# Optimization experiments

Hardware: AMD Instinct MI355X
Metric: run time of the kernel (lower is better)

The kernel has to match this reference:

```python
import math
import jax
import jax.numpy as jnp
from jax import lax
import numpy as np

D_MODEL = 2048
BATCH = 2
SEQ = 16384
DEPTH = 2

HEAD_DIM = 64
NSA_HEADS = 16
NSA_KV_HEADS = 2
NSA_HPG = NSA_HEADS // NSA_KV_HEADS
CMP_LEN = 32
CMP_STRIDE = 16
CMP_HIDDEN = 128
SLC_BLOCK = 64
N_SELECT = 16
NSA_WINDOW = 512
FORCE_BONUS = 1e4
SWA_HEADS = 16
SWA_KV_HEADS = 2
SWA_HPG = SWA_HEADS // SWA_KV_HEADS
SWA_WINDOW = 128
REL_BUCKETS = 32
REL_EXACT = 16
REL_MAX_DIST = 2048
PEER_HEADS = 8
PEER_NKEYS = 128
PEER_EXPERTS = PEER_NKEYS * PEER_NKEYS
PEER_QDIM = 256
PEER_TOPK = 16
PEER_CHUNK = 128

Q_BLOCK = 128
NEG = -1e30
RMS_EPS = 1e-6
NSA_Q_W = NSA_HEADS * HEAD_DIM
NSA_KV_W = NSA_KV_HEADS * HEAD_DIM
NSA_GATE_W = NSA_HEADS * 3
SWA_Q_W = SWA_HEADS * HEAD_DIM
SWA_KV_W = SWA_KV_HEADS * HEAD_DIM
MIX_WIDTH = NSA_Q_W + SWA_Q_W
PROJ_SPLITS = (NSA_Q_W, NSA_KV_W, NSA_KV_W, NSA_KV_W, NSA_KV_W, NSA_KV_W, NSA_KV_W, NSA_GATE_W, SWA_Q_W, SWA_KV_W, SWA_KV_W)
PROJ_WIDTH = sum(PROJ_SPLITS)
SLC_OFFSETS = (-1, 0, 1, 2, 3)
SLC_WEIGHTS = (1.0, 2.0, 2.0, 2.0, 1.0)


def rmsnorm(x, g):
    xf = x.astype(jnp.float32)
    y = xf * lax.rsqrt(jnp.mean(xf * xf, axis=-1, keepdims=True) + RMS_EPS)
    return (y * g.astype(jnp.float32)).astype(x.dtype)


def rel_bucket(dist):
    d = jnp.maximum(dist, 0)
    n_log = REL_BUCKETS - REL_EXACT
    large = REL_EXACT + (jnp.log(jnp.maximum(d, 1).astype(jnp.float32) / REL_EXACT)
                         / math.log(REL_MAX_DIST / REL_EXACT) * n_log).astype(jnp.int32)
    large = jnp.minimum(large, REL_BUCKETS - 1)
    return jnp.where(d < REL_EXACT, d, large)


def masked_softmax(logits, valid):
    p = jax.nn.softmax(jnp.where(valid, logits, NEG), axis=-1)
    return jnp.where(valid, p, 0.0)


def compress(k, pos, w1, w2):
    B, S, G, Dh = k.shape
    chunks = k.reshape(B, S // CMP_STRIDE, CMP_STRIDE, G, Dh)
    blocks = jnp.concatenate([chunks[:, :-1], chunks[:, 1:]], axis=2)
    blocks = blocks + pos[None, None, :, None, :]
    flat = jnp.moveaxis(blocks, 3, 2).reshape(B, blocks.shape[1], G, CMP_LEN * Dh)
    return jax.nn.gelu(flat @ w1) @ w2


def hybrid_mixer(xn, w_in, cmp_pos_k, cmp_w1_k, cmp_w2_k, cmp_pos_v, cmp_w1_v, cmp_w2_v,
                 sinks, rel_bias, w_out):
    B, S, _ = xn.shape
    f32 = jnp.float32
    GA, GB = NSA_KV_HEADS, SWA_KV_HEADS
    NS = S // SLC_BLOCK
    n_sel = min(N_SELECT, NS)
    scale = HEAD_DIM ** -0.5
    offs = [int(c) for c in np.cumsum(PROJ_SPLITS)[:-1]]
    (q_a, kc, vc, ks, vs, kw, vw, gate_a, q_b, k_b, v_b) = jnp.split(xn @ w_in, offs, axis=-1)

    q_a = q_a.reshape(B, S, GA, NSA_HPG, HEAD_DIM)
    q_b = q_b.reshape(B, S, GB, SWA_HPG, HEAD_DIM)
    gate_a = jax.nn.sigmoid(gate_a).reshape(B, S, GA, NSA_HPG, 3)
    kc_c = compress(kc.reshape(B, S, GA, HEAD_DIM), cmp_pos_k, cmp_w1_k, cmp_w2_k)
    vc_c = compress(vc.reshape(B, S, GA, HEAD_DIM), cmp_pos_v, cmp_w1_v, cmp_w2_v)
    n_cmp = kc_c.shape[1]
    cmp_end = jnp.arange(n_cmp) * CMP_STRIDE + CMP_LEN - 1
    ks_blk = ks.reshape(B, NS, SLC_BLOCK, GA, HEAD_DIM).transpose(0, 3, 1, 2, 4)
    vs_blk = vs.reshape(B, NS, SLC_BLOCK, GA, HEAD_DIM).transpose(0, 3, 1, 2, 4)
    pad_a = ((0, 0), (NSA_WINDOW, 0), (0, 0), (0, 0))
    kw_pad = jnp.pad(kw.reshape(B, S, GA, HEAD_DIM), pad_a)
    vw_pad = jnp.pad(vw.reshape(B, S, GA, HEAD_DIM), pad_a)
    pad_b = ((0, 0), (SWA_WINDOW, 0), (0, 0), (0, 0))
    kb_pad = jnp.pad(k_b.reshape(B, S, GB, HEAD_DIM), pad_b)
    vb_pad = jnp.pad(v_b.reshape(B, S, GB, HEAD_DIM), pad_b)

    bias_a = rel_bias[:, :NSA_HEADS].reshape(REL_BUCKETS, GA, NSA_HPG).astype(f32)
    bias_b = rel_bias[:, NSA_HEADS:].reshape(REL_BUCKETS, GB, SWA_HPG).astype(f32)
    sink = sinks.astype(f32).reshape(1, GB, SWA_HPG, 1, 1)
    b_idx = jnp.arange(B)[:, None, None, None]
    g_idx = jnp.arange(GA)[None, :, None, None]
    blk_ids = jnp.arange(NS)
    slc_tok = jnp.arange(SLC_BLOCK)

    def token_bias(table, dist):
        return table[rel_bucket(dist)].transpose(2, 3, 0, 1)

    def query_block(i):
        q0 = i * Q_BLOCK
        pos_q = q0 + jnp.arange(Q_BLOCK)
        qa = lax.dynamic_slice_in_dim(q_a, q0, Q_BLOCK, axis=1)
        dt = qa.dtype

        dist_c = pos_q[:, None] - cmp_end[None, :]
        lg_c = jnp.einsum('bqghd,bcgd->bghqc', qa, kc_c, preferred_element_type=f32) * scale
        p_cmp = masked_softmax(lg_c + token_bias(bias_a, dist_c), dist_c >= 0)
        o_cmp = jnp.einsum('bghqc,bcgd->bqghd', p_cmp.astype(dt), vc_c)

        imp = jnp.pad(p_cmp.sum(axis=2), ((0, 0), (0, 0), (0, 0), (1, 1)))
        imp_s = jnp.zeros(imp.shape[:-1] + (NS,), f32)
        for r, w in zip(SLC_OFFSETS, SLC_WEIGHTS):
            imp_s = imp_s + w * imp[..., r + 1: r + 2 + 4 * (NS - 1): 4]
        cb = pos_q[:, None] // SLC_BLOCK
        j = blk_ids[None, :]
        forced = (j == 0) | (j == cb) | (j == cb - 1)
        score = jnp.where(j > cb, NEG, imp_s + jnp.where(forced, FORCE_BONUS, 0.0))
        _, sel = lax.top_k(score, n_sel)
        ks_g = ks_blk[b_idx, g_idx, sel].reshape(B, GA, Q_BLOCK, n_sel * SLC_BLOCK, HEAD_DIM)
        vs_g = vs_blk[b_idx, g_idx, sel].reshape(B, GA, Q_BLOCK, n_sel * SLC_BLOCK, HEAD_DIM)
        kpos = (sel[..., None] * SLC_BLOCK + slc_tok).reshape(B, GA, Q_BLOCK, n_sel * SLC_BLOCK)
        dist_s = pos_q[:, None] - kpos
        bias_s = jnp.moveaxis(bias_a[rel_bucket(dist_s), g_idx], -1, 2)
        lg_s = jnp.einsum('bqghd,bgqkd->bghqk', qa, ks_g, preferred_element_type=f32) * scale
        p_s = masked_softmax(lg_s + bias_s, (dist_s >= 0)[:, :, None])
        o_slc = jnp.einsum('bghqk,bgqkd->bqghd', p_s.astype(dt), vs_g)

        La = Q_BLOCK + NSA_WINDOW
        kwin = lax.dynamic_slice_in_dim(kw_pad, q0, La, axis=1)
        vwin = lax.dynamic_slice_in_dim(vw_pad, q0, La, axis=1)
        kpos_w = q0 - NSA_WINDOW + jnp.arange(La)
        dist_w = pos_q[:, None] - kpos_w[None, :]
        valid_w = (dist_w >= 0) & (dist_w < NSA_WINDOW) & (kpos_w[None, :] >= 0)
        lg_w = jnp.einsum('bqghd,blgd->bghql', qa, kwin, preferred_element_type=f32) * scale
        p_w = masked_softmax(lg_w + token_bias(bias_a, dist_w), valid_w)
        o_win = jnp.einsum('bghql,blgd->bqghd', p_w.astype(dt), vwin)

        g = lax.dynamic_slice_in_dim(gate_a, q0, Q_BLOCK, axis=1)
        o_a = g[..., 0:1] * o_cmp + g[..., 1:2] * o_slc + g[..., 2:3] * o_win

        qb = lax.dynamic_slice_in_dim(q_b, q0, Q_BLOCK, axis=1)
        Lb = Q_BLOCK + SWA_WINDOW
        kbw = lax.dynamic_slice_in_dim(kb_pad, q0, Lb, axis=1)
        vbw = lax.dynamic_slice_in_dim(vb_pad, q0, Lb, axis=1)
        kpos_b = q0 - SWA_WINDOW + jnp.arange(Lb)
        dist_b = pos_q[:, None] - kpos_b[None, :]
        valid_b = (dist_b >= 0) & (dist_b < SWA_WINDOW) & (kpos_b[None, :] >= 0)
        lg_b = jnp.einsum('bqghd,blgd->bghql', qb, kbw, preferred_element_type=f32) * scale
        lg_b = jnp.where(valid_b, lg_b + token_bias(bias_b, dist_b), NEG)
        m = jnp.maximum(lg_b.max(axis=-1, keepdims=True), sink)
        e = jnp.exp(lg_b - m)
        p_b = e / (e.sum(axis=-1, keepdims=True) + jnp.exp(sink - m))
        o_b = jnp.einsum('bghql,blgd->bqghd', p_b.astype(dt), vbw)

        return jnp.concatenate([o_a.reshape(B, Q_BLOCK, NSA_Q_W),
                                o_b.reshape(B, Q_BLOCK, SWA_Q_W)], axis=-1)

    out = lax.map(query_block, jnp.arange(S // Q_BLOCK))
    out = out.transpose(1, 0, 2, 3).reshape(B, S, MIX_WIDTH)
    return out @ w_out


def peer(xn, wq, subkeys, u, v):
    B, S, D = xn.shape
    T = B * S
    xt = xn.reshape(T, D)
    q = (xt @ wq).reshape(T, PEER_HEADS, 2, PEER_QDIM // 2).astype(jnp.float32)
    s1 = jnp.einsum('thd,nd->thn', q[:, :, 0], subkeys[0].astype(jnp.float32))
    s2 = jnp.einsum('thd,nd->thn', q[:, :, 1], subkeys[1].astype(jnp.float32))
    v1, i1 = lax.top_k(s1, PEER_TOPK)
    v2, i2 = lax.top_k(s2, PEER_TOPK)
    cand = (v1[..., :, None] + v2[..., None, :]).reshape(T, PEER_HEADS, PEER_TOPK * PEER_TOPK)
    sc, ci = lax.top_k(cand, PEER_TOPK)
    e1 = jnp.take_along_axis(i1, ci // PEER_TOPK, axis=-1)
    e2 = jnp.take_along_axis(i2, ci % PEER_TOPK, axis=-1)
    idx = e1 * PEER_NKEYS + e2
    gate = jax.nn.softmax(sc, axis=-1).astype(xn.dtype)
    n_ch = T // PEER_CHUNK

    def chunk(args):
        xc, ic, gc = args
        h = jax.nn.gelu(jnp.einsum('cd,chkd->chk', xc, u[ic]))
        return jnp.einsum('chk,chkd->cd', gc * h, v[ic])

    out = lax.map(chunk, (xt.reshape(n_ch, PEER_CHUNK, D),
                          idx.reshape(n_ch, PEER_CHUNK, PEER_HEADS, PEER_TOPK),
                          gate.reshape(n_ch, PEER_CHUNK, PEER_HEADS, PEER_TOPK)))
    return out.reshape(B, S, D)


def setup_inputs(seed: int = 0) -> dict:
    key = jax.random.key(seed)
    ks = jax.random.split(key, 18)

    def nrm(k, shape, s):
        return jax.random.normal(k, shape, jnp.float32) * s

    return {
        'x': nrm(ks[0], (BATCH, SEQ, D_MODEL), 1.0),
        'attn_norm': 1.0 + nrm(ks[1], (DEPTH, D_MODEL), 0.02),
        'w_in': nrm(ks[2], (DEPTH, D_MODEL, PROJ_WIDTH), D_MODEL ** -0.5),
        'cmp_pos_k': nrm(ks[3], (DEPTH, CMP_LEN, HEAD_DIM), 0.1),
        'cmp_w1_k': nrm(ks[4], (DEPTH, CMP_LEN * HEAD_DIM, CMP_HIDDEN), (CMP_LEN * HEAD_DIM) ** -0.5),
        'cmp_w2_k': nrm(ks[5], (DEPTH, CMP_HIDDEN, HEAD_DIM), CMP_HIDDEN ** -0.5),
        'cmp_pos_v': nrm(ks[6], (DEPTH, CMP_LEN, HEAD_DIM), 0.1),
        'cmp_w1_v': nrm(ks[7], (DEPTH, CMP_LEN * HEAD_DIM, CMP_HIDDEN), (CMP_LEN * HEAD_DIM) ** -0.5),
        'cmp_w2_v': nrm(ks[8], (DEPTH, CMP_HIDDEN, HEAD_DIM), CMP_HIDDEN ** -0.5),
        'sinks': nrm(ks[9], (DEPTH, SWA_HEADS), 0.5),
        'w_out': nrm(ks[10], (DEPTH, MIX_WIDTH, D_MODEL), MIX_WIDTH ** -0.5),
        'ffn_norm': 1.0 + nrm(ks[11], (DEPTH, D_MODEL), 0.02),
        'peer_wq': nrm(ks[12], (DEPTH, D_MODEL, PEER_HEADS * PEER_QDIM), D_MODEL ** -0.5),
# ... rest of the reference not shown
```

## Files before the change

kernel.hip:

```cpp
#include <hip/hip_runtime.h>
#include <cstdio>
#include <cstdint>
__device__ __forceinline__ int opaque_tid() { int t = threadIdx.x; asm volatile("" : "+v"(t)); return t; }
namespace pg8 {
#define PG8_LAS __attribute__((address_space(3)))
typedef unsigned short bf16_t;
typedef short bf16x8 __attribute__((ext_vector_type(8)));
typedef float f32x4 __attribute__((ext_vector_type(4)));
typedef unsigned u32x4 __attribute__((ext_vector_type(4)));
constexpr int BM = 256, BK = 64, HALF = 128, HTB = HALF * BK * 2  , STAGE_BYTES = 8 * HTB, NXCD = 8, WGM = 8;

__host__ __device__ __forceinline__ int lds_byte(int r, int c) { const int st = (r >> 4) * 2 + (c >> 5), rr = r & 15, cc = c & 31, ob = rr * 64 + cc * 2; return st * 1024 + (ob ^ (((ob >> 9) & 1) << 5)); }
__host__ __device__ __forceinline__ void stage_rc(int b, int& R, int& C) { const int st = b / 1024, sb = b % 1024, swz = sb ^ (((sb >> 9) & 1) << 5); R = (st >> 1) * 16 + swz / 64; C = (st & 1) * 32 + (swz % 64) / 2; }
__host__ __device__ __forceinline__ int perm32(int rho) { const int n = rho >> 4, i = rho & 15; return 8 * (i >> 2) + 4 * n + (i & 3); }

struct Unit { int pm, pn; };
struct Gemm { const bf16_t* A; const bf16_t* Bt; int M, N, K; };

struct StaticOrder {
    int nM, nN, nwg, G, c;
    __host__ __device__ void init(int M, int N, int G_, int c_) { nM = M / BM; nN = N / BM; nwg = nM * nN; G = G_; c = c_; }
    __host__ __device__ bool next(int i, Unit& u) const {
        const long L = (long)i * G + c; if (L >= nwg) return false;
        int wgid = (int)L; { const int q = nwg / NXCD, r = nwg % NXCD, xcd = wgid % NXCD, off = wgid / NXCD; wgid = (xcd < r ? xcd * (q + 1) : r * (q + 1) + (xcd - r) * q) + off; }
// ... 153 lines not shown
#undef PG8_LDA
#undef PG8_LDB
#undef PG8_MMA
#undef PG8_WAIT_V
#undef PG8_WAIT_L
#undef PG8_BAR
#undef PG8_SCHED
}
}

#include <hip/hip_cooperative_groups.h>
namespace cg = cooperative_groups;

#define DI __device__ __forceinline__
#define LAS __attribute__((address_space(3)))
typedef unsigned short bf16_t;
typedef short bf16x8 __attribute__((ext_vector_type(8)));
typedef float f32x4 __attribute__((ext_vector_type(4)));
typedef float f32x2 __attribute__((ext_vector_type(2)));
typedef float f32x16 __attribute__((ext_vector_type(16)));
typedef unsigned u32x4 __attribute__((ext_vector_type(4)));
typedef unsigned u32x2 __attribute__((ext_vector_type(2)));
typedef __bf16 bf16v2 __attribute__((ext_vector_type(2)));

#define MFMA32(a, b, c) __builtin_amdgcn_mfma_f32_32x32x16_bf16((a), (b), (c), 0, 0, 0)
#define MFMA16(a, b, c) __builtin_amdgcn_mfma_f32_16x16x32_bf16((a), (b), (c), 0, 0, 0)
#define LDS_WAIT() asm volatile("s_waitcnt lgkmcnt(0)" ::: "memory")

constexpr int NB = 2, S = 16384, D = 2048, M = NB * S, NLAYER = 2;
constexpr int NPROJ = 3120, NP = 3328;
constexpr int C_QA = 0, C_QB = 1024, C_KC = 2048, C_VC = 2176, C_KS = 2304, C_VS = 2432, C_KW = 2560, C_VW = 2688, C_KB = 2816, C_VB = 2944, C_GATE = 3072;
constexpr int NCP = 1024;
constexpr int NEXP = 16384;
constexpr float NEGF = -1e30f;

constexpr size_t MiB = 1u << 20;
constexpr size_t WS_WIN = 0;
constexpr size_t WS_WOUT = 28 * MiB;
constexpr size_t WS_WQ = 46 * MiB;
constexpr size_t WS_CW1 = 64 * MiB;
constexpr size_t WS_SUBK = 67 * MiB;
constexpr size_t WS_KC = 68 * MiB;
constexpr size_t WS_VCT = 69 * MiB;
constexpr size_t WS_VST = 70 * MiB;
constexpr size_t WS_VWT = 78 * MiB;
constexpr size_t WS_VBT = 86 * MiB;
constexpr size_t WS_IDX = 96 * MiB;
constexpr size_t WS_GATE = 112 * MiB;
constexpr size_t WS_GSUM = 94 * MiB;
constexpr size_t WS_U = 128 * MiB;
constexpr size_t WS_V = 256 * MiB;
constexpr size_t WS_KSF = 192 * MiB, WS_KWF = 200 * MiB, WS_KBF = 208 * MiB;
constexpr size_t WS_KMAX = 95 * MiB + 65536;
constexpr size_t WS_XN = 384 * MiB;
constexpr size_t WS_O = 512 * MiB;
constexpr size_t WS_Q2 = 640 * MiB;
constexpr size_t WS_P = 768 * MiB;
constexpr size_t WS_END = 1000 * MiB;

constexpr int LDS_BYTES = 139264;
constexpr int NTHREADS = 512;

struct Args {
    const float* x; const float* attn_norm; const float* w_in; const float* cmp_pos_k; const float* cmp_w1_k; const float* cmp_w2_k;
    const float* cmp_pos_v; const float* cmp_w1_v; const float* cmp_w2_v; const float* sinks; const float* w_out; const float* ffn_norm;
    const float* peer_wq; const float* peer_subkeys; const float* peer_u; const float* peer_v; const float* rel_bias; const float* final_norm;
    float* out; unsigned char* ws; int ph_lo, ph_hi;
};

DI unsigned f2bf(float f) { unsigned u = __builtin_bit_cast(unsigned, f); return (u + 0x7fffu + ((u >> 16) & 1u)) >> 16; }
DI unsigned pk2(float lo, float hi) { const f32x2 v = {lo, hi}; return __builtin_bit_cast(unsigned, __builtin_convertvector(v, bf16v2)); }
DI float bflo(unsigned w) { return __builtin_bit_cast(float, w << 16); }
DI float bfhi(unsigned w) { return __builtin_bit_cast(float, w & 0xffff0000u); }
DI float bf2f(bf16_t v) { return __builtin_bit_cast(float, (unsigned)v << 16); }
DI float wave_sum(float v) {
#pragma unroll
    for (int o = 1; o < 64; o <<= 1) v += __shfl_xor(v, o);
    return v;
}
DI float gelu_tanh(float x) {
    const float y = 0.7978845608028654f * (x + 0.044715f * x * x * x);
    const float t = __expf(2.f * y);
    const float th = 1.f - 2.f / (t + 1.f);
    return 0.5f * x * (1.f + th);
}
DI float sigmoidf_(float x) { return 1.f / (1.f + __expf(-x)); }
DI int crow(int r, int hi) { return (r & 3) + 8 * (r >> 2) + 4 * hi; }
DI int rel_bucket(int d) {
    const float lf = __log2f((float)(d < 1 ? 1 : d));
    int b = 16 + (int)((lf - 4.0f) * (16.0f / 7.0f));
    b = b > 31 ? 31 : b;
    return d < 16 ? d : b;
}
DI bf16x8 pack8(float a0, float a1, float a2, float a3, float a4, float a5, float a6, float a7) {
    u32x4 p; p.x = pk2(a0, a1); p.y = pk2(a2, a3); p.z = pk2(a4, a5); p.w = pk2(a6, a7);
    return __builtin_bit_cast(bf16x8, p);
}

DI int win_srccol(int n) {
    if (n < 1024) return n;
    if (n < 2048) return 1840 + (n - 1024);
    if (n < 2816) return 1024 + (n - 2048);
    if (n < 3072) return 2864 + (n - 2816);
    if (n < 3120) return 1792 + (n - 3072);
    return -1;
}
template <bool WIN>
DI void transpose_item(const float* W, int K, int Nsrc, bf16_t* WT, int k0, int n0, LAS float* scr, int lane) {
    const int nd = n0 + (lane & 31);
    const int ns = WIN ? win_srccol(nd) : nd;
#pragma unroll 8
    for (int i = 0; i < 32; ++i) { const int kk = 2 * i + (lane >> 5); scr[kk * 33 + (lane & 31)] = ns >= 0 ? W[(size_t)(k0 + kk) * Nsrc + ns] : 0.f; }
    LDS_WAIT();
    const int c = lane & 7;
#pragma unroll
    for (int j = 0; j < 4; ++j) { const int n = (lane >> 3) + 8 * j; const LAS float* s = scr + (8 * c) * 33 + n;
        u32x4 o; o.x = pk2(s[0 * 33], s[1 * 33]); o.y = pk2(s[2 * 33], s[3 * 33]); o.z = pk2(s[4 * 33], s[5 * 33]); o.w = pk2(s[6 * 33], s[7 * 33]);
        *(u32x4*)(WT + (size_t)(n0 + n) * K + k0 + 8 * c) = o; }
    LDS_WAIT();
}
template <bool WIN>
DI void transpose_matrix(const float* W, int K, int Nsrc, int Ndst, bf16_t* WT, LAS float* scr, int lane, int gw, int NGW) {
    const int nblk = Ndst / 32, nitems = (K / 64) * nblk;
    for (int it = gw; it < nitems; it += NGW) transpose_item<WIN>(W, K, Nsrc, WT, 64 * (it / nblk), 32 * (it % nblk), scr, lane);
}
DI void convert_rows(const float* src, bf16_t* dst, size_t n8, size_t gt, size_t ngt) {
    for (size_t i = gt; i < n8; i += ngt) {
        const f32x4 a = ((const f32x4*)src)[2 * i], b = ((const f32x4*)src)[2 * i + 1];
        u32x4 o; o.x = pk2(a.x, a.y); o.y = pk2(a.z, a.w); o.z = pk2(b.x, b.y); o.w = pk2(b.z, b.w);
        ((u32x4*)dst)[i] = o;
    }
}
constexpr float U_SCALE = 512.f, V_SCALE = 64.f;
DI void convert_rows_fp8(const float* src, unsigned char* dst, size_t n16, float scale, size_t gt, size_t ngt) {
    for (size_t i = gt; i < n16; i += ngt) {
        const f32x4 a = ((const f32x4*)src)[4 * i] * scale, b = ((const f32x4*)src)[4 * i + 1] * scale, c = ((const f32x4*)src)[4 * i + 2] * scale, d = ((const f32x4*)src)[4 * i + 3] * scale;
        u32x4 o;
        o.x = (unsigned)__builtin_amdgcn_cvt_pk_fp8_f32(a.z, a.w, __builtin_amdgcn_cvt_pk_fp8_f32(a.x, a.y, 0, false), true);
        o.y = (unsigned)__builtin_amdgcn_cvt_pk_fp8_f32(b.z, b.w, __builtin_amdgcn_cvt_pk_fp8_f32(b.x, b.y, 0, false), true);
        o.z = (unsigned)__builtin_amdgcn_cvt_pk_fp8_f32(c.z, c.w, __builtin_amdgcn_cvt_pk_fp8_f32(c.x, c.y, 0, false), true);
        o.w = (unsigned)__builtin_amdgcn_cvt_pk_fp8_f32(d.z, d.w, __builtin_amdgcn_cvt_pk_fp8_f32(d.x, d.y, 0, false), true);
        ((u32x4*)dst)[i] = o;
    }
}
DI void phase_prologue(const Args& a, LAS unsigned char* lds) {
    const int tid = opaque_tid(), lane = tid & 63, wave = tid >> 6;
    if (blockIdx.x == 0 && tid < 32) ((unsigned*)(a.ws + WS_KMAX))[tid] = 0u;
    const int gw = blockIdx.x * 8 + wave, NGW = gridDim.x * 8;
    LAS float* scr = (LAS float*)(lds + wave * 8448);
    unsigned char* ws = a.ws;
    for (int l = 0; l < NLAYER; ++l) {
        transpose_matrix<true>(a.w_in + (size_t)l * D * NPROJ, D, NPROJ, NP, (bf16_t*)(ws + WS_WIN) + (size_t)l * NP * D, scr, lane, gw, NGW);
        transpose_matrix<false>(a.w_out + (size_t)l * D * D, D, D, D, (bf16_t*)(ws + WS_WOUT) + (size_t)l * D * D, scr, lane, gw, NGW);
        transpose_matrix<false>(a.peer_wq + (size_t)l * D * D, D, D, D, (bf16_t*)(ws + WS_WQ) + (size_t)l * D * D, scr, lane, gw, NGW);
        transpose_matrix<false>(a.cmp_w1_k + (size_t)l * 2048 * 128, 2048, 128, 128, (bf16_t*)(ws + WS_CW1) + (size_t)(l * 2 + 0) * 128 * 2048, scr, lane, gw, NGW);
        transpose_matrix<false>(a.cmp_w1_v + (size_t)l * 2048 * 128, 2048, 128, 128, (bf16_t*)(ws + WS_CW1) + (size_t)(l * 2 + 1) * 128 * 2048, scr, lane, gw, NGW);
    }
    const size_t gt = (size_t)blockIdx.x * NTHREADS + tid, ngt = (size_t)gridDim.x * NTHREADS;
    convert_rows_fp8(a.peer_u, ws + WS_U, (size_t)NLAYER * NEXP * D / 16, U_SCALE, gt, ngt);
    convert_rows_fp8(a.peer_v, ws + WS_V, (size_t)NLAYER * NEXP * D / 16, V_SCALE, gt, ngt);
    convert_rows(a.peer_subkeys, (bf16_t*)(ws + WS_SUBK), (size_t)NLAYER * 2 * 128 * 128 / 8, gt, ngt);
}

DI void phase_rms_bf16(const float* X, const float* g, bf16_t* XN) {
    const int tid = opaque_tid(), lane = tid & 63, wave = tid >> 6;
    const int gw = blockIdx.x * 8 + wave, NGW = gridDim.x * 8;
    f32x4 gv[8];
#pragma unroll
    for (int j = 0; j < 8; ++j) gv[j] = ((const f32x4*)g)[lane + 64 * j];
    for (int m = gw; m < M; m += NGW) {
        const f32x4* xr = (const f32x4*)(X + (size_t)m * D);
        f32x4 v[8]; float s = 0.f;
#pragma unroll
        for (int j = 0; j < 8; ++j) { v[j] = xr[lane + 64 * j]; s += (v[j].x * v[j].x + v[j].y * v[j].y) + (v[j].z * v[j].z + v[j].w * v[j].w); }
        const float rstd = rsqrtf(wave_sum(s) * (1.f / D) + 1e-6f);
        u32x2* o8 = (u32x2*)(XN + (size_t)m * D);
#pragma unroll
        for (int j = 0; j < 8; ++j) { const f32x4 y = v[j] * rstd * gv[j]; u32x2 w; w.x = pk2(y.x, y.y); w.y = pk2(y.z, y.w); o8[lane + 64 * j] = w; }
    }
}
DI void phase_rms_final(float* X, const float* g) {
    const int tid = opaque_tid(), lane = tid & 63, wave = tid >> 6;
    const int gw = blockIdx.x * 8 + wave, NGW = gridDim.x * 8;
    f32x4 gv[8];
#pragma unroll
    for (int j = 0; j < 8; ++j) gv[j] = ((const f32x4*)g)[lane + 64 * j];
    for (int m = gw; m < M; m += NGW) {
        f32x4* xr = (f32x4*)(X + (size_t)m * D);
        f32x4 v[8]; float s = 0.f;
#pragma unroll
        for (int j = 0; j < 8; ++j) { v[j] = xr[lane + 64 * j]; s += (v[j].x * v[j].x + v[j].y * v[j].y) + (v[j].z * v[j].z + v[j].w * v[j].w); }
        const float rstd = rsqrtf(wave_sum(s) * (1.f / D) + 1e-6f);
#pragma unroll
        for (int j = 0; j < 8; ++j) xr[lane + 64 * j] = v[j] * rstd * gv[j];
    }
}

struct EpiResid {
    static constexpr bool PERM = false, AFTER_DRAIN = false;
    const float* base; float* out; int ldc;
    DI void operator()(const pg8::f32x4 (&acc)[2][2][4][2], const pg8::Unit& u, int wr, int wc, int fr, int fq) const {
        const int col0 = u.pn * pg8::BM + wc * 32 + 4 * fq;
#pragma unroll
        for (int ai = 0; ai < 2; ++ai)
#pragma unroll
            for (int m = 0; m < 4; ++m) {
                const size_t off = (size_t)(u.pm * pg8::BM + ai * pg8::HALF + wr * 64 + m * 16 + fr) * ldc + col0;
#pragma unroll
                for (int bj = 0; bj < 2; ++bj)
#pragma unroll
                    for (int n = 0; n < 2; ++n) { const size_t o = off + bj * pg8::HALF + n * 16; const pg8::f32x4 bs = *(const pg8::f32x4*)(base + o); *(pg8::f32x4*)(out + o) = bs + acc[ai][bj][m][n]; }
                asm volatile("" ::: "memory");
            }
    }
};

DI void phase_prep(const Args& a, int layer, LAS unsigned char* lds) {
    const int tid = opaque_tid(), lane = tid & 63, wave = tid >> 6;
    const int gw = blockIdx.x * 8 + wave, NGW = gridDim.x * 8;
    unsigned char* ws = a.ws;
    const bf16_t* P = (const bf16_t*)(ws + WS_P);
    {
        LAS bf16_t* scr = (LAS bf16_t*)(lds + wave * 9216);
        for (int it = gw; it < 6 * 4 * 256; it += NGW) {
            const int which = it / 1024, bg = (it / 256) & 3, st = it & 255, b = bg >> 1, g = bg & 1;
            if (which >= 3) {
                const int srccol = (which == 3 ? C_KS : which == 4 ? C_KW : C_KB) + g * 64;
                bf16_t* dst = (bf16_t*)(ws + (which == 3 ? WS_KSF : which == 4 ? WS_KWF : WS_KBF)) + (size_t)bg * 64 * S + (size_t)st * 4096;
                float rmax = 0.f;
#pragma unroll
                for (int i = 0; i < 8; ++i) { const int tok = i * 8 + (lane >> 3), q = lane & 7;
                    const u32x4 v = *(const u32x4*)(P + (size_t)(b * S + st * 64 + tok) * NP + srccol + q * 8);
                    const int pos = which == 3 ? (((tok >> 4) * 2 + (q >> 2)) * 64 + (q & 3) * 16 + (tok & 15))
                                               : ((tok >> 5) * 256 + (q >> 1) * 64 + (q & 1) * 32 + (tok & 31));
                    *(u32x4*)(dst + pos * 8) = v;
                    float ss = bflo(v.x) * bflo(v.x) + bfhi(v.x) * bfhi(v.x) + bflo(v.y) * bflo(v.y) + bfhi(v.y) * bfhi(v.y)
                             + bflo(v.z) * bflo(v.z) + bfhi(v.z) * bfhi(v.z) + bflo(v.w) * bflo(v.w) + bfhi(v.w) * bfhi(v.w);
                    ss += __shfl_xor(ss, 1); ss += __shfl_xor(ss, 2); ss += __shfl_xor(ss, 4);
                    rmax = fmaxf(rmax, ss); }
                rmax = fmaxf(rmax, __shfl_xor(rmax, 8)); rmax = fmaxf(rmax, __shfl_xor(rmax, 16)); rmax = fmaxf(rmax, __shfl_xor(rmax, 32));
                if (lane == 0) atomicMax((unsigned*)(ws + WS_KMAX) + (layer * 4 + (which - 3)) * 4 + bg, __builtin_bit_cast(unsigned, rmax));
                continue;
            }
            const int srccol = (which == 0 ? C_VS : which == 1 ? C_VW : C_VB) + g * 64;
            bf16_t* dst = (bf16_t*)(ws + (which == 0 ? WS_VST : which == 1 ? WS_VWT : WS_VBT)) + (size_t)bg * 64 * S + (size_t)st * 4096;
#pragma unroll
            for (int i = 0; i < 8; ++i) { const int tok = i * 8 + (lane >> 3), ch = lane & 7;
                const u32x4 v = *(const u32x4*)(P + (size_t)(b * S + st * 64 + tok) * NP + srccol + ch * 8);
                *(LAS u32x4*)(scr + tok * 72 + ch * 8) = v; }
            LDS_WAIT();
#pragma unroll
            for (int f = 0; f < 8; ++f) {
                int d, kb0, kstep;
                if (which == 0) { const int j = f >> 2, dt = f & 3, hh = lane & 15, qd = lane >> 4; d = 16 * dt + hh; kb0 = 16 * j + 4 * qd; kstep = 32; }
                else { const int tl = f >> 2, j = (f >> 1) & 1, dt = f & 1, c = lane & 31, hi = lane >> 5; d = dt * 32 + c; kb0 = tl * 32 + 16 * j + 4 * hi; kstep = 8; }
                unsigned e[8];
#pragma unroll
                for (int i = 0; i < 8; ++i) e[i] = scr[(kb0 + (i & 3) + kstep * (i >> 2)) * 72 + d];
                u32x4 o; o.x = e[0] | (e[1] << 16); o.y = e[2] | (e[3] << 16); o.z = e[4] | (e[5] << 16); o.w = e[6] | (e[7] << 16);
                *(u32x4*)(dst + (f * 64 + lane) * 8) = o;
            }
            LDS_WAIT();
        }
    }
    {
// ... 579 lines not shown
    return (bflo(xa.x) * a0.x + bfhi(xa.x) * a0.y + bflo(xa.y) * a1.x + bfhi(xa.y) * a1.y) + (bflo(xa.z) * a2.x + bfhi(xa.z) * a2.y + bflo(xa.w) * a3.x + bfhi(xa.w) * a3.y)
         + (bflo(xb.x) * a4.x + bfhi(xb.x) * a4.y + bflo(xb.y) * a5.x + bfhi(xb.y) * a5.y) + (bflo(xb.z) * a6.x + bfhi(xb.z) * a6.y + bflo(xb.w) * a7.x + bfhi(xb.w) * a7.y);
}
DI void axpy16(float (&acc)[32], int o, float g, const u32x4 w) {
    const f32x2 a0 = FP8_LO(w.x), a1 = FP8_HI(w.x), a2 = FP8_LO(w.y), a3 = FP8_HI(w.y), a4 = FP8_LO(w.z), a5 = FP8_HI(w.z), a6 = FP8_LO(w.w), a7 = FP8_HI(w.w);
    acc[o + 0] += g * a0.x; acc[o + 1] += g * a0.y; acc[o + 2] += g * a1.x; acc[o + 3] += g * a1.y; acc[o + 4] += g * a2.x; acc[o + 5] += g * a2.y; acc[o + 6] += g * a3.x; acc[o + 7] += g * a3.y;
    acc[o + 8] += g * a4.x; acc[o + 9] += g * a4.y; acc[o + 10] += g * a5.x; acc[o + 11] += g * a5.y; acc[o + 12] += g * a6.x; acc[o + 13] += g * a6.y; acc[o + 14] += g * a7.x; acc[o + 15] += g * a7.y;
}
DI void gat_load8(const unsigned char* base, int idlo, int idhi, int g4, unsigned lo16, u32x4 (&buf)[8]) {
    const int ids = g4 < 16 ? idlo : idhi, e0 = (g4 & 15) * 4;
#pragma unroll
    for (int j = 0; j < 4; ++j) { const unsigned of = (unsigned)__shfl(ids, e0 + j) * (unsigned)D + lo16; buf[2 * j] = *(const u32x4*)(base + of); buf[2 * j + 1] = *(const u32x4*)(base + of + 1024u); }
}
DI float dots4(const u32x4 (&xp)[4], const u32x4 b0, const u32x4 b1, const u32x4 b2, const u32x4 b3, const u32x4 b4, const u32x4 b5, const u32x4 b6, const u32x4 b7, int lane) {
    const float d0 = dot16p(xp[0], xp[1], b0) + dot16p(xp[2], xp[3], b1); __builtin_amdgcn_sched_barrier(0);
    const float d1 = dot16p(xp[0], xp[1], b2) + dot16p(xp[2], xp[3], b3); __builtin_amdgcn_sched_barrier(0);
    const float d2 = dot16p(xp[0], xp[1], b4) + dot16p(xp[2], xp[3], b5); __builtin_amdgcn_sched_barrier(0);
    const float d3 = dot16p(xp[0], xp[1], b6) + dot16p(xp[2], xp[3], b7); __builtin_amdgcn_sched_barrier(0);
    const bool p1 = lane & 1, p2 = lane & 2;
    const float b0s = (p1 ? d1 : d0) + __shfl_xor(p1 ? d0 : d1, 1);
    const float b1s = (p1 ? d3 : d2) + __shfl_xor(p1 ? d2 : d3, 1);
    float cs = (p2 ? b1s : b0s) + __shfl_xor(p2 ? b0s : b1s, 2);
    cs += __shfl_xor(cs, 4); cs += __shfl_xor(cs, 8); cs += __shfl_xor(cs, 16); cs += __shfl_xor(cs, 32);
    return cs;
}
DI void phase_peer_u(const Args& a, int layer) {
    const int tid = opaque_tid(), lane = tid & 63, wave = tid >> 6;
    const int gw = blockIdx.x * 8 + wave, NGW = gridDim.x * 8;
    unsigned char* ws = a.ws;
    const bf16_t* XN = (const bf16_t*)(ws + WS_XN);
    const unsigned char* U = ws + WS_U + (size_t)layer * NEXP * D;
    const unsigned lo16 = (unsigned)lane * 16u;
    const int* IDX = (const int*)(ws + WS_IDX);
    float* GATE = (float*)(ws + WS_GATE);
    const float* GSUM = (const float*)(ws + WS_GSUM);
    int m = gw;
    if (m < M) {
        int idA = IDX[(size_t)m * 128 + lane], idB = IDX[(size_t)m * 128 + 64 + lane];
        u32x4 xp[4];
#pragma unroll
        for (int q = 0; q < 4; ++q) xp[q] = *(const u32x4*)(XN + (size_t)m * D + (q >> 1) * 1024 + lane * 16 + (q & 1) * 8);
        u32x4 cur[8];
        gat_load8(U, idA, idB, 0, lo16, cur);
#pragma unroll 1
        for (; m < M; m += NGW) {
            const int mn = m + NGW < M ? m + NGW : m;
            const int idAn = IDX[(size_t)mn * 128 + lane], idBn = IDX[(size_t)mn * 128 + 64 + lane];
            u32x4 xpn[4];
#pragma unroll
            for (int q = 0; q < 4; ++q) xpn[q] = *(const u32x4*)(XN + (size_t)mn * D + (q >> 1) * 1024 + lane * 16 + (q & 1) * 8);
            const float glA = GATE[(size_t)m * 128 + lane] * GSUM[(size_t)m * 8 + (lane >> 4)] * (1.f / V_SCALE);
            const float glB = GATE[(size_t)m * 128 + 64 + lane] * GSUM[(size_t)m * 8 + 4 + (lane >> 4)] * (1.f / V_SCALE);
            float ghA = 0.f, ghB = 0.f;
#pragma unroll 1
            for (int g4 = 0; g4 < 32; ++g4) {
                u32x4 nxt[8];
                if (g4 < 31) gat_load8(U, idA, idB, g4 + 1, lo16, nxt); else gat_load8(U, idAn, idBn, 0, lo16, nxt);
                const float c0 = dots4(xp, cur[0], cur[1], cur[2], cur[3], cur[4], cur[5], cur[6], cur[7], lane);
                const float hv = gelu_tanh(c0 * (1.f / U_SCALE));
                const bool mine = (lane >> 2) == (g4 & 15);
                if (g4 < 16) ghA = mine ? hv * glA : ghA; else ghB = mine ? hv * glB : ghB;
#pragma unroll
                for (int j = 0; j < 8; ++j) cur[j] = nxt[j];
            }
            GATE[(size_t)m * 128 + lane] = ghA; GATE[(size_t)m * 128 + 64 + lane] = ghB;
            idA = idAn; idB = idBn;
#pragma unroll
            for (int q = 0; q < 4; ++q) xp[q] = xpn[q];
        }
    }
}
DI void phase_peer_v(const Args& a, int layer) {
    const int tid = opaque_tid(), lane = tid & 63, wave = tid >> 6;
    const int gw = blockIdx.x * 8 + wave, NGW = gridDim.x * 8;
    unsigned char* ws = a.ws;
    const unsigned char* V = ws + WS_V + (size_t)layer * NEXP * D;
    const unsigned lo16 = (unsigned)lane * 16u;
    const int* IDX = (const int*)(ws + WS_IDX);
    const float* GH = (const float*)(ws + WS_GATE);
    int m = gw;
    if (m < M) {
        int idA = IDX[(size_t)m * 128 + lane], idB = IDX[(size_t)m * 128 + 64 + lane];
        u32x4 cur[8];
        gat_load8(V, idA, idB, 0, lo16, cur);
#pragma unroll 1
        for (; m < M; m += NGW) {
            const int mn = m + NGW < M ? m + NGW : m;
            const int idAn = IDX[(size_t)mn * 128 + lane], idBn = IDX[(size_t)mn * 128 + 64 + lane];
            const float ghA = GH[(size_t)m * 128 + lane], ghB = GH[(size_t)m * 128 + 64 + lane];
            float acc[32];
#pragma unroll
            for (int i = 0; i < 32; ++i) acc[i] = 0.f;
#pragma unroll 1
            for (int g4 = 0; g4 < 32; ++g4) {
                u32x4 nxt[8];
                if (g4 < 31) gat_load8(V, idA, idB, g4 + 1, lo16, nxt); else gat_load8(V, idAn, idBn, 0, lo16, nxt);
                const float ghs = g4 < 16 ? ghA : ghB;
#pragma unroll
                for (int j = 0; j < 4; ++j) { const float gv = __shfl(ghs, (g4 & 15) * 4 + j); axpy16(acc, 0, gv, cur[2 * j]); axpy16(acc, 16, gv, cur[2 * j + 1]); __builtin_amdgcn_sched_barrier(0); }
#pragma unroll
                for (int j = 0; j < 8; ++j) cur[j] = nxt[j];
            }
            idA = idAn; idB = idBn;
            float ss = 0.f;
#pragma unroll
            for (int q = 0; q < 4; ++q) {
                const f32x4* hp = (const f32x4*)(a.out + (size_t)m * D + (q >> 1) * 1024 + lane * 16 + (q & 1) * 8);
                const f32x4 h0 = hp[0], h1 = hp[1];
                acc[q * 8 + 0] += h0.x; acc[q * 8 + 1] += h0.y; acc[q * 8 + 2] += h0.z; acc[q * 8 + 3] += h0.w;
                acc[q * 8 + 4] += h1.x; acc[q * 8 + 5] += h1.y; acc[q * 8 + 6] += h1.z; acc[q * 8 + 7] += h1.w;
#pragma unroll
                for (int e = 0; e < 8; ++e) ss += acc[q * 8 + e] * acc[q * 8 + e];
// ... 52 lines not shown
    const unsigned G = gridDim.x * gridDim.y * gridDim.z;
    unsigned sum, cnt, mine, sp = 0u;
    for (;;) {
        sum = 0u; cnt = 0u; mine = 0u;
#pragma unroll
        for (unsigned j = 0; j < 16; ++j) { const unsigned c = xb_ld(&bar[XB_XCNT(j)]); sum += c; cnt += (c > 0u) ? 1u : 0u; mine = (j == x) ? c : mine; }
        if (sum == G) break;
        __builtin_amdgcn_s_sleep(1);
        if ((++sp & 255u) == 0u) { if (xb_ld(&bar[XB_TMO])) break; if (sp > XB_SPIN_CAP) { atomicAdd(&bar[XB_TMO], 1u); break; } }
    }
    nloc = mine > 0u ? mine : 1u; nx = cnt > 0u ? cnt : 1u;
}

__device__ __forceinline__ void xcd_barrier(const XcdBarrier& b) {
    asm volatile("s_waitcnt vmcnt(0)" ::: "memory");
    __syncthreads();
    if (threadIdx.x == 0) {
        unsigned* bar = b.bar;
        __builtin_amdgcn_s_waitcnt(0);
        unsigned nloc = b.st[0], nx = b.st[1];
        if (nloc == 0u) { xcd_barrier_complete(bar, b.x, nloc, nx); b.st[0] = nloc; b.st[1] = nx; }
        const unsigned old = xb_add(&bar[XB_XSUB(b.x)], 1u);
        const unsigned gen = old / nloc;
        if (old + 1u == (gen + 1u) * nloc) {
            __builtin_amdgcn_fence(__ATOMIC_RELEASE, "agent");
            asm volatile("s_waitcnt vmcnt(0)" ::: "memory");
            const unsigned og = xb_add(&bar[XB_TOP], 1u);
            const unsigned tg = og / nx;
            if (og + 1u == (tg + 1u) * nx) xb_add(&bar[XB_TOPGEN], 1u);
            else XB_SPIN(xb_ld(&bar[XB_TOPGEN]) == tg, bar);
            __builtin_amdgcn_fence(__ATOMIC_ACQUIRE, "agent");
            xb_add(&bar[XB_XGEN(b.x)], 1u);
            asm volatile("s_waitcnt vmcnt(0)" ::: "memory");
        } else {
            XB_SPIN(xb_ld(&bar[XB_XGEN(b.x)]) == gen, bar);
            __builtin_amdgcn_fence(__ATOMIC_ACQUIRE, "agent");
            asm volatile("s_waitcnt vmcnt(0)" ::: "memory");
        }
    }
    __syncthreads();
}

constexpr int NPHASE = 22, PH_PER_LAYER = 10;
template <int KIND>
DI void run_phase(const Args& a, int layer, LAS unsigned char* lds) {
    unsigned char* ws = a.ws;
    if constexpr (KIND == 0) { phase_prologue(a, lds); phase_rms_bf16(a.x, a.attn_norm, (bf16_t*)(ws + WS_XN)); }
    if constexpr (KIND == 1) phase_rms_bf16(layer == 0 ? a.x : a.out, a.attn_norm + (size_t)layer * D, (bf16_t*)(ws + WS_XN));
    if constexpr (KIND == 2 || KIND == 7) {
        const bool inproj = KIND == 2;
        const int N = inproj ? C_GATE : D, ldw = inproj ? NP : D;
        pg8::Gemm g{(const bf16_t*)(ws + WS_XN), (const bf16_t*)(ws + (inproj ? WS_WIN : WS_WQ)) + (size_t)layer * ldw * D, M, N, D};
        pg8::StaticOrder So; So.init(M, N, (int)gridDim.x, (int)blockIdx.x);
        pg8::EpiBf16<0> E{(bf16_t*)(ws + (inproj ? WS_P : WS_Q2)), ldw, nullptr, 0, 0, 1.f};
        pg8::gemm_phase<pg8::EpiBf16<0>, pg8::StaticOrder, true, true>(lds, g, So, E);
    }
    if constexpr (KIND == 3) phase_prep(a, layer, lds);
    if constexpr (KIND == 4) phase_attn(a, layer, lds);
    if constexpr (KIND == 5) {
        pg8::Gemm g{(const bf16_t*)(ws + WS_O), (const bf16_t*)(ws + WS_WOUT) + (size_t)layer * D * D, M, D, D};
        pg8::StaticOrder So; So.init(M, D, (int)gridDim.x, (int)blockIdx.x);
        EpiResid E{layer == 0 ? a.x : a.out, a.out, D};
        pg8::gemm_phase<EpiResid, pg8::StaticOrder, true, true>(lds, g, So, E);
    }
    if constexpr (KIND == 6) phase_rms_bf16(a.out, a.ffn_norm + (size_t)layer * D, (bf16_t*)(ws + WS_XN));
    if constexpr (KIND == 8) phase_peer_select(a, layer, lds);
    if constexpr (KIND == 9) phase_peer_u(a, layer);
    if constexpr (KIND == 14) phase_peer_v(a, layer);
    if constexpr (KIND == 10) phase_rms_final(a.out, a.final_norm);
}

#ifndef MK_PER_PHASE
#define MK_PER_PHASE 0
#endif

#if MK_PER_PHASE
template <int KIND>
__global__ void __launch_bounds__(NTHREADS, 2) k_phase(Args a, int layer) {
    extern __shared__ __attribute__((aligned(16))) unsigned char lds_raw[];
    run_phase<KIND>(a, layer, (LAS unsigned char*)lds_raw);
}
template <int KIND> static void launch_phase(const Args& a, int layer, int grid, hipStream_t stream) {
    static bool attr = false;
    if (!attr) { (void)hipFuncSetAttribute((const void*)k_phase<KIND>, hipFuncAttributeMaxDynamicSharedMemorySize, LDS_BYTES); attr = true; }
    hipLaunchKernelGGL(k_phase<KIND>, dim3(grid), dim3(NTHREADS), LDS_BYTES, stream, a, layer);
}
#else
__global__ void __launch_bounds__(NTHREADS, 2) hybrid_fwd(Args a) {
    extern __shared__ __attribute__((aligned(16))) unsigned char lds_raw[];
    LAS unsigned char* lds = (LAS unsigned char*)lds_raw;
    volatile LAS unsigned* bst = (volatile LAS unsigned*)(lds + LDS_BYTES - 16);
    if (threadIdx.x < 4) bst[threadIdx.x] = 0u;
    __syncthreads();
    const XcdBarrier xbar = xcd_barrier_post((unsigned*)(a.ws + WS_BAR), bst);
    bool first_seam = true;
#pragma unroll 1
    for (int ph = a.ph_lo; ph < a.ph_hi; ++ph) {
        if (ph == NPHASE - 1 || ph == 1 + PH_PER_LAYER || ph == 1) continue;
        if (ph == 0) run_phase<0>(a, 0, lds);
        else if (ph == NPHASE - 1) run_phase<10>(a, 0, lds);
        else {
            const int layer = (ph - 1) / PH_PER_LAYER, k = (ph - 1) % PH_PER_LAYER;
            if (k == 0) run_phase<1>(a, layer, lds);
            else if (k == 1) run_phase<2>(a, layer, lds);
            else if (k == 2) run_phase<3>(a, layer, lds);
            else if (k == 3) run_phase<4>(a, layer, lds);
            else if (k == 4) run_phase<5>(a, layer, lds);
            else if (k == 5) run_phase<6>(a, layer, lds);
            else if (k == 6) run_phase<7>(a, layer, lds);
            else if (k == 7) run_phase<8>(a, layer, lds);
            else if (k == 8) run_phase<9>(a, layer, lds);
            else run_phase<14>(a, layer, lds);
        }
        if (ph + 1 < a.ph_hi) { if (first_seam) { cg::this_grid().sync(); first_seam = false; } else xcd_barrier(xbar); }
    }
}
#endif

extern "C" void kernel_launch(void* const* d_in, const int* in_sizes, int n_in, void* d_out, int out_size, void* d_ws, size_t ws_size, hipStream_t stream) {
    static int grid = 0;
    if (grid == 0) {
        if (n_in != 18 || out_size != M * D || ws_size < WS_END) { fprintf(stderr, "kernel_launch: unexpected shapes (n_in %d, out %d, ws %zu)\n", n_in, out_size, ws_size); grid = -1; return; }
        int dev = 0, cus = 0;
        if (hipGetDevice(&dev) != hipSuccess || hipDeviceGetAttribute(&cus, hipDeviceAttributeMultiprocessorCount, dev) != hipSuccess) { grid = -1; return; }
#if !MK_PER_PHASE
        if (hipFuncSetAttribute((const void*)hybrid_fwd, hipFuncAttributeMaxDynamicSharedMemorySize, LDS_BYTES) != hipSuccess) { fprintf(stderr, "kernel_launch: hipFuncSetAttribute failed\n"); grid = -1; return; }
        int per_cu = 0;
        if (hipOccupancyMaxActiveBlocksPerMultiprocessor(&per_cu, (const void*)hybrid_fwd, NTHREADS, LDS_BYTES) != hipSuccess || per_cu < 1) fprintf(stderr, "kernel_launch: occupancy query says %d\n", per_cu);
        (void)hipGetLastError();
#endif
        grid = cus;
    }
    if (grid < 0) return;
    Args a{};
    a.x = (const float*)d_in[0]; a.attn_norm = (const float*)d_in[1]; a.w_in = (const float*)d_in[2]; a.cmp_pos_k = (const float*)d_in[3];
    a.cmp_w1_k = (const float*)d_in[4]; a.cmp_w2_k = (const float*)d_in[5]; a.cmp_pos_v = (const float*)d_in[6]; a.cmp_w1_v = (const float*)d_in[7];
    a.cmp_w2_v = (const float*)d_in[8]; a.sinks = (const float*)d_in[9]; a.w_out = (const float*)d_in[10]; a.ffn_norm = (const float*)d_in[11];
    a.peer_wq = (const float*)d_in[12]; a.peer_subkeys = (const float*)d_in[13]; a.peer_u = (const float*)d_in[14]; a.peer_v = (const float*)d_in[15];
    a.rel_bias = (const float*)d_in[16]; a.final_norm = (const float*)d_in[17];
    a.out = (float*)d_out; a.ws = (unsigned char*)d_ws;
    a.ph_lo = 0; a.ph_hi = NPHASE;
#if MK_PER_PHASE
    launch_phase<0>(a, 0, grid, stream);
    for (int l = 0; l < NLAYER; ++l) {
        launch_phase<2>(a, l, grid, stream); launch_phase<3>(a, l, grid, stream);
        launch_phase<4>(a, l, grid, stream); launch_phase<5>(a, l, grid, stream); launch_phase<6>(a, l, grid, stream);
        launch_phase<7>(a, l, grid, stream); launch_phase<8>(a, l, grid, stream); launch_phase<9>(a, l, grid, stream); launch_phase<14>(a, l, grid, stream);
    }
#else
    (void)hipMemsetAsync((unsigned char*)d_ws + WS_BAR, 0, 16384, stream);
    void* args[] = {&a};
    const hipError_t e = hipLaunchCooperativeKernel((const void*)hybrid_fwd, dim3(grid), dim3(NTHREADS), args, LDS_BYTES, stream);
    if (e != hipSuccess) fprintf(stderr, "kernel_launch: cooperative launch failed: %s (grid %d)\n", hipGetErrorString(e), grid);
#endif
}
```

Before: 9.994 ms.

## Fold FFN RMSNorm into residual GEMM epilogue and PEER weights

Removes the standalone FFN RMSNorm phase (and its grid barrier) by having the w_out residual epilogue emit bf16 h and per-row partial sums of squares. The norm gain is folded into the peer_wq and peer_u weights during the prologue, and the per-row rstd is applied in the query-projection epilogue and in the PEER U-dot scaling. This saves a full read/write pass over the activations and one barrier per layer. In exchange the epilogues do extra reductions and stores, and normalization now happens after the bf16/fp8 matmuls, which changes rounding behaviour.

```diff
diff --git a/kernel.hip b/kernel.hip
--- a/kernel.hip
+++ b/kernel.hip
@@ -229,6 +229,7 @@
 constexpr size_t WS_V = 256 * MiB;
 constexpr size_t WS_KSF = 192 * MiB, WS_KWF = 200 * MiB, WS_KBF = 208 * MiB;
 constexpr size_t WS_KMAX = 95 * MiB + 65536;
+constexpr size_t WS_RSS = 192 * MiB + 24 * MiB;
 constexpr size_t WS_XN = 384 * MiB;
 constexpr size_t WS_O = 512 * MiB;
 constexpr size_t WS_Q2 = 640 * MiB;
@@ -283,11 +284,11 @@
     return -1;
 }
 template <bool WIN>
-DI void transpose_item(const float* W, int K, int Nsrc, bf16_t* WT, int k0, int n0, LAS float* scr, int lane) {
+DI void transpose_item(const float* W, int K, int Nsrc, bf16_t* WT, int k0, int n0, LAS float* scr, int lane, const float* gk = nullptr) {
     const int nd = n0 + (lane & 31);
     const int ns = WIN ? win_srccol(nd) : nd;
 #pragma unroll 8
-    for (int i = 0; i < 32; ++i) { const int kk = 2 * i + (lane >> 5); scr[kk * 33 + (lane & 31)] = ns >= 0 ? W[(size_t)(k0 + kk) * Nsrc + ns] : 0.f; }
+    for (int i = 0; i < 32; ++i) { const int kk = 2 * i + (lane >> 5); scr[kk * 33 + (lane & 31)] = (ns >= 0 ? W[(size_t)(k0 + kk) * Nsrc + ns] : 0.f) * (gk ? gk[k0 + kk] : 1.f); }
     LDS_WAIT();
     const int c = lane & 7;
 #pragma unroll
@@ -297,9 +298,9 @@
     LDS_WAIT();
 }
 template <bool WIN>
-DI void transpose_matrix(const float* W, int K, int Nsrc, int Ndst, bf16_t* WT, LAS float* scr, int lane, int gw, int NGW) {
+DI void transpose_matrix(const float* W, int K, int Nsrc, int Ndst, bf16_t* WT, LAS float* scr, int lane, int gw, int NGW, const float* gk = nullptr) {
     const int nblk = Ndst / 32, nitems = (K / 64) * nblk;
-    for (int it = gw; it < nitems; it += NGW) transpose_item<WIN>(W, K, Nsrc, WT, 64 * (it / nblk), 32 * (it % nblk), scr, lane);
+    for (int it = gw; it < nitems; it += NGW) transpose_item<WIN>(W, K, Nsrc, WT, 64 * (it / nblk), 32 * (it % nblk), scr, lane, gk);
 }
 DI void convert_rows(const float* src, bf16_t* dst, size_t n8, size_t gt, size_t ngt) {
     for (size_t i = gt; i < n8; i += ngt) {
@@ -309,9 +310,10 @@
     }
 }
 constexpr float U_SCALE = 512.f, V_SCALE = 64.f;
-DI void convert_rows_fp8(const float* src, unsigned char* dst, size_t n16, float scale, size_t gt, size_t ngt) {
+DI void convert_rows_fp8(const float* src, unsigned char* dst, size_t n16, float scale, size_t gt, size_t ngt, const float* gnorm = nullptr) {
     for (size_t i = gt; i < n16; i += ngt) {
-        const f32x4 a = ((const f32x4*)src)[4 * i] * scale, b = ((const f32x4*)src)[4 * i + 1] * scale, c = ((const f32x4*)src)[4 * i + 2] * scale, d = ((const f32x4*)src)[4 * i + 3] * scale;
+        f32x4 a = ((const f32x4*)src)[4 * i] * scale, b = ((const f32x4*)src)[4 * i + 1] * scale, c = ((const f32x4*)src)[4 * i + 2] * scale, d = ((const f32x4*)src)[4 * i + 3] * scale;
+        if (gnorm) { const f32x4* gp = (const f32x4*)(gnorm + ((16 * i) / ((size_t)NEXP * D)) * D + (16 * i) % D); a = a * gp[0]; b = b * gp[1]; c = c * gp[2]; d = d * gp[3]; }
         u32x4 o;
         o.x = (unsigned)__builtin_amdgcn_cvt_pk_fp8_f32(a.z, a.w, __builtin_amdgcn_cvt_pk_fp8_f32(a.x, a.y, 0, false), true);
         o.y = (unsigned)__builtin_amdgcn_cvt_pk_fp8_f32(b.z, b.w, __builtin_amdgcn_cvt_pk_fp8_f32(b.x, b.y, 0, false), true);
@@ -329,12 +331,12 @@
     for (int l = 0; l < NLAYER; ++l) {
         transpose_matrix<true>(a.w_in + (size_t)l * D * NPROJ, D, NPROJ, NP, (bf16_t*)(ws + WS_WIN) + (size_t)l * NP * D, scr, lane, gw, NGW);
         transpose_matrix<false>(a.w_out + (size_t)l * D * D, D, D, D, (bf16_t*)(ws + WS_WOUT) + (size_t)l * D * D, scr, lane, gw, NGW);
-        transpose_matrix<false>(a.peer_wq + (size_t)l * D * D, D, D, D, (bf16_t*)(ws + WS_WQ) + (size_t)l * D * D, scr, lane, gw, NGW);
+        transpose_matrix<false>(a.peer_wq + (size_t)l * D * D, D, D, D, (bf16_t*)(ws + WS_WQ) + (size_t)l * D * D, scr, lane, gw, NGW, a.ffn_norm + (size_t)l * D);
         transpose_matrix<false>(a.cmp_w1_k + (size_t)l * 2048 * 128, 2048, 128, 128, (bf16_t*)(ws + WS_CW1) + (size_t)(l * 2 + 0) * 128 * 2048, scr, lane, gw, NGW);
         transpose_matrix<false>(a.cmp_w1_v + (size_t)l * 2048 * 128, 2048, 128, 128, (bf16_t*)(ws + WS_CW1) + (size_t)(l * 2 + 1) * 128 * 2048, scr, lane, gw, NGW);
     }
     const size_t gt = (size_t)blockIdx.x * NTHREADS + tid, ngt = (size_t)gridDim.x * NTHREADS;
-    convert_rows_fp8(a.peer_u, ws + WS_U, (size_t)NLAYER * NEXP * D / 16, U_SCALE, gt, ngt);
+    convert_rows_fp8(a.peer_u, ws + WS_U, (size_t)NLAYER * NEXP * D / 16, U_SCALE, gt, ngt, a.ffn_norm);
     convert_rows_fp8(a.peer_v, ws + WS_V, (size_t)NLAYER * NEXP * D / 16, V_SCALE, gt, ngt);
     convert_rows(a.peer_subkeys, (bf16_t*)(ws + WS_SUBK), (size_t)NLAYER * 2 * 128 * 128 / 8, gt, ngt);
 }
@@ -375,19 +377,48 @@
 
 struct EpiResid {
     static constexpr bool PERM = false, AFTER_DRAIN = false;
-    const float* base; float* out; int ldc;
+    const float* base; float* out; int ldc; bf16_t* hb; float* rss;
     DI void operator()(const pg8::f32x4 (&acc)[2][2][4][2], const pg8::Unit& u, int wr, int wc, int fr, int fq) const {
         const int col0 = u.pn * pg8::BM + wc * 32 + 4 * fq;
 #pragma unroll
         for (int ai = 0; ai < 2; ++ai)
 #pragma unroll
             for (int m = 0; m < 4; ++m) {
-                const size_t off = (size_t)(u.pm * pg8::BM + ai * pg8::HALF + wr * 64 + m * 16 + fr) * ldc + col0;
+                const int row = u.pm * pg8::BM + ai * pg8::HALF + wr * 64 + m * 16 + fr;
+                const size_t off = (size_t)row * ldc + col0;
+                float ssq = 0.f;
 #pragma unroll
                 for (int bj = 0; bj < 2; ++bj)
 #pragma unroll
-                    for (int n = 0; n < 2; ++n) { const size_t o = off + bj * pg8::HALF + n * 16; const pg8::f32x4 bs = *(const pg8::f32x4*)(base + o); *(pg8::f32x4*)(out + o) = bs + acc[ai][bj][m][n]; }
+                    for (int n = 0; n < 2; ++n) { const size_t o = off + bj * pg8::HALF + n * 16; const pg8::f32x4 bs = *(const pg8::f32x4*)(base + o); const pg8::f32x4 v = bs + acc[ai][bj][m][n];
+                        *(pg8::f32x4*)(out + o) = v; ssq += (v[0] * v[0] + v[1] * v[1]) + (v[2] * v[2] + v[3] * v[3]);
+                        u32x2 w; w.x = pk2(v[0], v[1]); w.y = pk2(v[2], v[3]); *(u32x2*)(hb + o) = w; }
+                ssq += __shfl_xor(ssq, 16); ssq += __shfl_xor(ssq, 32);
+                if (fq == 0) rss[(size_t)row * 32 + u.pn * 4 + wc] = ssq;
                 asm volatile("" ::: "memory");
+            }
+    }
+};
+struct EpiBf16RS {
+    static constexpr bool PERM = true, AFTER_DRAIN = false;
+    bf16_t* O; int ldc; const float* rss;
+    DI void operator()(const pg8::f32x4 (&acc)[2][2][4][2], const pg8::Unit& u, int wr, int wc, int fr, int fq) const {
+        const int row0 = u.pm * pg8::BM + wr * 64 + fr, col0 = u.pn * pg8::BM + wc * 32 + 8 * fq;
+#pragma unroll
+        for (int ai = 0; ai < 2; ++ai)
+#pragma unroll
+            for (int m = 0; m < 4; ++m) {
+                const int row = row0 + ai * pg8::HALF + m * 16;
+                float sc = 1.f;
+                if (rss) { const pg8::f32x4* rp = (const pg8::f32x4*)(rss + (size_t)row * 32); pg8::f32x4 t = rp[0];
+#pragma unroll
+                    for (int j = 1; j < 8; ++j) t += rp[j];
+                    sc = rsqrtf(((t[0] + t[1]) + (t[2] + t[3])) * (1.f / D) + 1e-6f); }
+                bf16_t* rowp = O + (size_t)row * ldc + col0;
+#pragma unroll
+                for (int bj = 0; bj < 2; ++bj) { const pg8::f32x4 v0 = acc[ai][bj][m][0] * sc, v1 = acc[ai][bj][m][1] * sc;
+                    u32x4 w; w.x = pk2(v0[0], v0[1]); w.y = pk2(v0[2], v0[3]); w.z = pk2(v1[0], v1[1]); w.w = pk2(v1[2], v1[3]);
+                    *(u32x4*)(rowp + bj * pg8::HALF) = w; }
             }
     }
 };
@@ -1073,12 +1104,13 @@
             const float glA = GATE[(size_t)m * 128 + lane] * GSUM[(size_t)m * 8 + (lane >> 4)] * (1.f / V_SCALE);
             const float glB = GATE[(size_t)m * 128 + 64 + lane] * GSUM[(size_t)m * 8 + 4 + (lane >> 4)] * (1.f / V_SCALE);
             float ghA = 0.f, ghB = 0.f;
+            const float rstdu = __builtin_bit_cast(float, __builtin_amdgcn_readfirstlane(__builtin_bit_cast(int, rsqrtf(wave_sum(lane < 32 ? ((const float*)(ws + WS_RSS))[((size_t)layer * M + m) * 32 + lane] : 0.f) * (1.f / D) + 1e-6f) * (1.f / U_SCALE))));
 #pragma unroll 1
             for (int g4 = 0; g4 < 32; ++g4) {
                 u32x4 nxt[8];
                 if (g4 < 31) gat_load8(U, idA, idB, g4 + 1, lo16, nxt); else gat_load8(U, idAn, idBn, 0, lo16, nxt);
                 const float c0 = dots4(xp, cur[0], cur[1], cur[2], cur[3], cur[4], cur[5], cur[6], cur[7], lane);
-                const float hv = gelu_tanh(c0 * (1.f / U_SCALE));
+                const float hv = gelu_tanh(c0 * rstdu);
                 const bool mine = (lane >> 2) == (g4 & 15);
                 if (g4 < 16) ghA = mine ? hv * glA : ghA; else ghB = mine ? hv * glB : ghB;
 #pragma unroll
@@ -1237,15 +1269,15 @@
         const int N = inproj ? C_GATE : D, ldw = inproj ? NP : D;
         pg8::Gemm g{(const bf16_t*)(ws + WS_XN), (const bf16_t*)(ws + (inproj ? WS_WIN : WS_WQ)) + (size_t)layer * ldw * D, M, N, D};
         pg8::StaticOrder So; So.init(M, N, (int)gridDim.x, (int)blockIdx.x);
-        pg8::EpiBf16<0> E{(bf16_t*)(ws + (inproj ? WS_P : WS_Q2)), ldw, nullptr, 0, 0, 1.f};
-        pg8::gemm_phase<pg8::EpiBf16<0>, pg8::StaticOrder, true, true>(lds, g, So, E);
+        EpiBf16RS E{(bf16_t*)(ws + (inproj ? WS_P : WS_Q2)), ldw, inproj ? nullptr : (const float*)(ws + WS_RSS) + (size_t)layer * M * 32};
+        pg8::gemm_phase<EpiBf16RS, pg8::StaticOrder, true, true>(lds, g, So, E);
     }
     if constexpr (KIND == 3) phase_prep(a, layer, lds);
     if constexpr (KIND == 4) phase_attn(a, layer, lds);
     if constexpr (KIND == 5) {
         pg8::Gemm g{(const bf16_t*)(ws + WS_O), (const bf16_t*)(ws + WS_WOUT) + (size_t)layer * D * D, M, D, D};
         pg8::StaticOrder So; So.init(M, D, (int)gridDim.x, (int)blockIdx.x);
-        EpiResid E{layer == 0 ? a.x : a.out, a.out, D};
+        EpiResid E{layer == 0 ? a.x : a.out, a.out, D, (bf16_t*)(ws + WS_XN), (float*)(ws + WS_RSS) + (size_t)layer * M * 32};
         pg8::gemm_phase<EpiResid, pg8::StaticOrder, true, true>(lds, g, So, E);
     }
     if constexpr (KIND == 6) phase_rms_bf16(a.out, a.ffn_norm + (size_t)layer * D, (bf16_t*)(ws + WS_XN));
@@ -1281,7 +1313,7 @@
     bool first_seam = true;
 #pragma unroll 1
     for (int ph = a.ph_lo; ph < a.ph_hi; ++ph) {
-        if (ph == NPHASE - 1 || ph == 1 + PH_PER_LAYER || ph == 1) continue;
+        if (ph == NPHASE - 1 || ph == 1 + PH_PER_LAYER || ph == 1 || ph == 6 || ph == 6 + PH_PER_LAYER) continue;
         if (ph == 0) run_phase<0>(a, 0, lds);
         else if (ph == NPHASE - 1) run_phase<10>(a, 0, lds);
         else {
@@ -1329,7 +1361,7 @@
     launch_phase<0>(a, 0, grid, stream);
     for (int l = 0; l < NLAYER; ++l) {
         launch_phase<2>(a, l, grid, stream); launch_phase<3>(a, l, grid, stream);
-        launch_phase<4>(a, l, grid, stream); launch_phase<5>(a, l, grid, stream); launch_phase<6>(a, l, grid, stream);
+        launch_phase<4>(a, l, grid, stream); launch_phase<5>(a, l, grid, stream);
         launch_phase<7>(a, l, grid, stream); launch_phase<8>(a, l, grid, stream); launch_phase<9>(a, l, grid, stream); launch_phase<14>(a, l, grid, stream);
     }
 #else
```

Measured after the change: 9.988 ms. No clear change (-0.1%).
